# Kernel optimization log

Measured on AMD Instinct MI355X. Metric: run time of the kernel, lower is better.

The kernel has to match this reference:

```python
import math
import jax
import jax.numpy as jnp
from jax import lax

D_MODEL = 1024
BATCH = 16
SEQ = 2048
DEPTH = 4

GRID_W = 64
CTX_LEN = 256
N_MIXERS = 4
N_A = (DEPTH + 3) // N_MIXERS
N_B = (DEPTH + 2) // N_MIXERS
N_C = (DEPTH + 1) // N_MIXERS
N_D = DEPTH // N_MIXERS
EPS = 1e-6
ROPE_THETA = 10000.0
Q_BLOCK = 128

D_RNN = 1280
RG_BLOCKS = 8
RG_BW = D_RNN // RG_BLOCKS
RG_CONV = 4
RG_CONV_LEFT = 2
RG_C = 8.0

NA_HEADS = 16
NA_DH = D_MODEL // NA_HEADS
NA_KR = 8
NA_KC = 16

GQA_HEADS = 16
GQA_KV = 4
GQA_GROUP = GQA_HEADS // GQA_KV
GQA_DH = D_MODEL // GQA_HEADS

DIFF_HEADS = 8
DIFF_DH = D_MODEL // (2 * DIFF_HEADS)

D_FF = 2816
FFN_CONV = 3


def rmsnorm(x, g):
    xf = x.astype(jnp.float32)
    y = xf * lax.rsqrt(jnp.mean(xf * xf, axis=-1, keepdims=True) + EPS)
    return (y * g).astype(x.dtype)


def modulate(z, shift, scale):
    return z * (1.0 + scale) + shift


def dwconv(x, w, b, left):
    K, L = w.shape[0], x.shape[1]
    xp = jnp.pad(x, ((0, 0), (left, K - 1 - left), (0, 0)))
    y = b + w[0] * xp[:, 0:L]
    for k in range(1, K):
        y = y + w[k] * xp[:, k:k + L]
    return y


def axial_rope(L, dh):
    t = jnp.arange(L)
    row = (t // GRID_W).astype(jnp.float32)
    col = (t % GRID_W).astype(jnp.float32)
    n = dh // 4
    inv = ROPE_THETA ** (-jnp.arange(n, dtype=jnp.float32) / n)
    ang = jnp.concatenate([row[:, None] * inv, col[:, None] * inv], axis=-1)
    return jnp.cos(ang), jnp.sin(ang)


def apply_rope(x, cos, sin):
    x1, x2 = jnp.split(x, 2, axis=-1)
    return jnp.concatenate([x1 * cos - x2 * sin, x1 * sin + x2 * cos], axis=-1).astype(x.dtype)


def softmax_attend(q, k, v, scale):
    s = jnp.einsum('bkgqd,bksd->bkgqs', q, k).astype(jnp.float32) * scale
    p = jax.nn.softmax(s, axis=-1).astype(v.dtype)
    return jnp.einsum('bkgqs,bksd->bkgqd', p, v)


def over_query_blocks(fn, q, q_axis, out_axis):
    L = q.shape[q_axis]
    nb = L // Q_BLOCK
    qb = q.reshape(q.shape[:q_axis] + (nb, Q_BLOCK) + q.shape[q_axis + 1:])
    o = lax.map(fn, jnp.moveaxis(qb, q_axis, 0))
    o = jnp.moveaxis(o, 0, out_axis)
    return o.reshape(o.shape[:out_axis] + (L,) + o.shape[out_axis + 2:])


def block_diag_linear(x, w, b):
    xb = x.reshape(x.shape[:-1] + (RG_BLOCKS, RG_BW))
    return jnp.einsum('blnj,njk->blnk', xb, w).reshape(x.shape) + b


def rglru_coeffs(xr, wa, ba, wx, bx, lam):
    xf = xr.astype(jnp.float32)
    r = jax.nn.sigmoid(block_diag_linear(xf, wa, ba))
    i = jax.nn.sigmoid(block_diag_linear(xf, wx, bx))
    log_a = -RG_C * r * jax.nn.softplus(-lam.astype(jnp.float32))
    return jnp.exp(log_a), jnp.sqrt(-jnp.expm1(2.0 * log_a)) * (i * xf)


def linear_scan(a, b, h0, reverse):
    def combine(e1, e2):
        a1, b1 = e1
        a2, b2 = e2
        return a1 * a2, a2 * b1 + b2
    a_cum, h = lax.associative_scan(combine, (a, b), reverse=reverse, axis=1)
    return h if h0 is None else h + a_cum * h0[:, None]


def rglru_mixer(zl, zc, w_in, conv_w, conv_b, wa, ba, wx, bx, lam, w_out, need_ctx):
    def branches(z):
        g, xr = jnp.split(z @ w_in, 2, axis=-1)
        return jax.nn.gelu(g), dwconv(xr, conv_w, conv_b, RG_CONV_LEFT)
    gl, xl = branches(zl)
    gc, xc = branches(zc)
    lat_states, ctx_states = [], []
    for d in range(2):
        rev = d == 1
        a_c, b_c = rglru_coeffs(xc, wa[d], ba[d], wx[d], bx[d], lam[d])
        s_c = linear_scan(a_c, b_c, None, rev)
        h0 = s_c[:, 0] if rev else s_c[:, -1]
        a_l, b_l = rglru_coeffs(xl, wa[d], ba[d], wx[d], bx[d], lam[d])
        lat_states.append(linear_scan(a_l, b_l, h0, rev))
        ctx_states.append(s_c)
    y_lat = (gl * (lat_states[0] + lat_states[1])) @ w_out
    y_ctx = (gc * (ctx_states[0] + ctx_states[1])) @ w_out if need_ctx else None
    return y_lat, y_ctx


def na_mixer(zl, zc, w_in, rpb, w_out, need_ctx):
    B, S, _ = zl.shape
    rows = S // GRID_W
    kr = min(NA_KR, rows)
    scale = NA_DH ** -0.5

    def heads(z):
        q, k, v = jnp.split(z @ w_in, 3, axis=-1)
        sh = lambda t: t.reshape(z.shape[0], z.shape[1], NA_HEADS, NA_DH).transpose(0, 2, 1, 3)
        return sh(q), sh(k), sh(v)

    ql, kl, vl = heads(zl)
    qc, kc, vc = heads(zc)
    grid = lambda t: t.reshape(B, NA_HEADS, rows, GRID_W, NA_DH)
    qg, kg, vg = grid(ql), grid(kl), grid(vl)

    cols = jnp.arange(GRID_W)
    col_start = jnp.clip(cols - NA_KC // 2, 0, GRID_W - NA_KC)
    col_in = (cols[None, :] >= col_start[:, None]) & (cols[None, :] < col_start[:, None] + NA_KC)
    col_idx = jnp.clip(cols[None, :] - cols[:, None] + NA_KC - 1, 0, 2 * NA_KC - 2)
    row_start = jnp.clip(jnp.arange(rows) - kr // 2, 0, rows - kr)

    def row_block(r):
        rs = row_start[r]
        qb = lax.dynamic_index_in_dim(qg, r, axis=2, keepdims=False)
        kb = lax.dynamic_slice_in_dim(kg, rs, kr, axis=2)
        vb = lax.dynamic_slice_in_dim(vg, rs, kr, axis=2)
        dr = rs + jnp.arange(kr) - r + NA_KR - 1
        bias = rpb[:, dr][:, :, col_idx].transpose(0, 2, 1, 3)
        s = jnp.einsum('bhqd,bhrkd->bhqrk', qb, kb).astype(jnp.float32) * scale + bias
        s = jnp.where(col_in[:, None, :], s, -jnp.inf)
        s_ctx = jnp.einsum('bhqd,bhcd->bhqc', qb, kc).astype(jnp.float32) * scale
        p = jax.nn.softmax(jnp.concatenate([s.reshape(B, NA_HEADS, GRID_W, kr * GRID_W), s_ctx], axis=-1), axis=-1).astype(vb.dtype)
        p_lat = p[..., :kr * GRID_W].reshape(B, NA_HEADS, GRID_W, kr, GRID_W)
        return jnp.einsum('bhqrk,bhrkd->bhqd', p_lat, vb) + jnp.einsum('bhqc,bhcd->bhqd', p[..., kr * GRID_W:], vc)

    o = lax.map(row_block, jnp.arange(rows))
    y_lat = o.transpose(1, 0, 3, 2, 4).reshape(B, S, D_MODEL) @ w_out
    y_ctx = None
    if need_ctx:
        oc = softmax_attend(qc[:, :, None], kc, vc, scale)[:, :, 0]
        y_ctx = oc.transpose(0, 2, 1, 3).reshape(B, zc.shape[1], D_MODEL) @ w_out
    return y_lat, y_ctx


def gqa_mixer(zl, zc, w_in, q_norm, k_norm, w_out, need_ctx):
    scale = GQA_DH ** -0.5
    cos, sin = axial_rope(zl.shape[1], GQA_DH)

    def heads(z):
        B, L, _ = z.shape
        q, k, v = jnp.split(z @ w_in, [GQA_HEADS * GQA_DH, (GQA_HEADS + GQA_KV) * GQA_DH], axis=-1)
        q = rmsnorm(q.reshape(B, L, GQA_KV, GQA_GROUP, GQA_DH), q_norm).transpose(0, 2, 3, 1, 4)
        k = rmsnorm(k.reshape(B, L, GQA_KV, GQA_DH), k_norm).transpose(0, 2, 1, 3)
        v = v.reshape(B, L, GQA_KV, GQA_DH).transpose(0, 2, 1, 3)
        return q, k, v

    def merge(o):
        return o.transpose(0, 3, 1, 2, 4).reshape(o.shape[0], o.shape[3], D_MODEL) @ w_out

    ql, kl, vl = heads(zl)
    qc, kc, vc = heads(zc)
    ql, kl = apply_rope(ql, cos, sin), apply_rope(kl, cos, sin)
    k_all = jnp.concatenate([kl, kc], axis=2)
    v_all = jnp.concatenate([vl, vc], axis=2)
    ol = over_query_blocks(lambda qb: softmax_attend(qb, k_all, v_all, scale), ql, 3, 3)
    y_ctx = merge(softmax_attend(qc, kc, vc, scale)) if need_ctx else None
    return merge(ol), y_ctx


def diff_mixer(zl, zc, w_in, lq1, lk1, lq2, lk2, subln_g, w_out, lambda_init, need_ctx):
    scale = DIFF_DH ** -0.5
    cos, sin = axial_rope(zl.shape[1], DIFF_DH)
    f32 = jnp.float32
    lam = (jnp.exp(jnp.sum(lq1.astype(f32) * lk1.astype(f32)))
           - jnp.exp(jnp.sum(lq2.astype(f32) * lk2.astype(f32))) + lambda_init)

    def heads(z):
        B, L, _ = z.shape
        q, k, v = jnp.split(z @ w_in, 3, axis=-1)
        q = q.reshape(B, L, DIFF_HEADS, 2, DIFF_DH).transpose(0, 2, 3, 1, 4)
        k = k.reshape(B, L, DIFF_HEADS, 2, DIFF_DH).transpose(0, 2, 3, 1, 4)
        v = v.reshape(B, L, DIFF_HEADS, 2 * DIFF_DH).transpose(0, 2, 1, 3)
        return q, k, v

    def attend(q, k, v):
        s = jnp.einsum('bhiqd,bhikd->bhiqk', q, k).astype(f32) * scale
        p = jax.nn.softmax(s, axis=-1)
        a = (p[:, :, 0] - lam * p[:, :, 1]).astype(v.dtype)
        return jnp.einsum('bhqk,bhkd->bhqd', a, v)

    def merge(o):
        o = rmsnorm(o, subln_g) * (1.0 - lambda_init)
        return o.transpose(0, 2, 1, 3).reshape(o.shape[0], o.shape[2], D_MODEL) @ w_out

    ql, kl, vl = heads(zl)
    qc, kc, vc = heads(zc)
    ql, kl = apply_rope(ql, cos, sin), apply_rope(kl, cos, sin)
    k_all = jnp.concatenate([kl, kc], axis=3)
    v_all = jnp.concatenate([vl, vc], axis=2)
    ol = over_query_blocks(lambda qb: attend(qb, k_all, v_all), ql, 3, 2)
    y_ctx = merge(attend(qc, kc, vc)) if need_ctx else None
    return merge(ol), y_ctx


def conv_ffn(z, w_up, conv_w, conv_b, w_down):
    u = dwconv(z @ w_up, conv_w, conv_b, FFN_CONV // 2)
    g, v = jnp.split(u, 2, axis=-1)
    return (jax.nn.silu(g) * v) @ w_down


def setup_inputs(seed: int = 0) -> dict:
    key = jax.random.key(seed)
    ks = iter(jax.random.split(key, 40))
    f32 = jnp.float32
    D = D_MODEL

    def nrm(shape, scale):
        return jax.random.normal(next(ks), shape, f32) * scale

    def gain(shape):
        return 1.0 + nrm(shape, 0.05)

    u = jax.random.uniform(next(ks), (N_A, 2, D_RNN), f32, 0.9, 0.999)
    return {
        'x': nrm((BATCH, SEQ, D), 1.0),
        'c': nrm((BATCH, D), 1.0),
        'ctx': nrm((BATCH, CTX_LEN, D), 1.0),
        'c_ctx': nrm((D,), 1.0),
        'mod_w': nrm((DEPTH, D, 6 * D), 0.5 * D ** -0.5),
        'mod_b': nrm((DEPTH, 6 * D), 0.02),
        'norm1_g': gain((DEPTH, D)),
        'norm2_g': gain((DEPTH, D)),
        'rg_w_in': nrm((N_A, D, 2 * D_RNN), D ** -0.5),
        'rg_conv_w': nrm((N_A, RG_CONV, D_RNN), RG_CONV ** -0.5),
        'rg_conv_b': nrm((N_A, D_RNN), 0.02),
        'rg_wa': nrm((N_A, 2, RG_BLOCKS, RG_BW, RG_BW), RG_BW ** -0.5),
        'rg_ba': nrm((N_A, 2, D_RNN), 0.02),
        'rg_wx': nrm((N_A, 2, RG_BLOCKS, RG_BW, RG_BW), RG_BW ** -0.5),
        'rg_bx': nrm((N_A, 2, D_RNN), 0.02),
# ... rest of the reference not shown
```

## Files before the change

### kernel.hip

```cpp
#include <hip/hip_runtime.h>
#include <hip/hip_cooperative_groups.h>
#include <hip/hip_bf16.h>
#include <cmath>
#include <cstdio>
#include <cstdint>
namespace cg = cooperative_groups;
namespace pg8 {
#define PG8_LAS __attribute__((address_space(3)))
typedef unsigned short bf16_t;
typedef short bf16x8 __attribute__((ext_vector_type(8)));
typedef float f32x4 __attribute__((ext_vector_type(4)));
typedef unsigned u32x4 __attribute__((ext_vector_type(4)));
constexpr int BM = 256, BK = 64, HALF = 128, HTB = HALF * BK * 2  , STAGE_BYTES = 8 * HTB, NXCD = 8, WGM = 8;

__host__ __device__ __forceinline__ int lds_byte(int r, int c) { const int st = (r >> 4) * 2 + (c >> 5), rr = r & 15, cc = c & 31, ob = rr * 64 + cc * 2; return st * 1024 + (ob ^ (((ob >> 9) & 1) << 5)); }
__host__ __device__ __forceinline__ void stage_rc(int b, int& R, int& C) { const int st = b / 1024, sb = b % 1024, swz = sb ^ (((sb >> 9) & 1) << 5); R = (st >> 1) * 16 + swz / 64; C = (st & 1) * 32 + (swz % 64) / 2; }
__host__ __device__ __forceinline__ int perm32(int rho) { const int n = rho >> 4, i = rho & 15; return 8 * (i >> 2) + 4 * n + (i & 3); }

struct Unit { int pm, pn; };
struct Gemm { const bf16_t* A; const bf16_t* Bt; int M, N, K, lda, ldb, kdiv, kmul; };

struct StaticOrder {
    int nM, nN, nwg, G, c;
    __host__ __device__ void init(int M, int N, int G_, int c_) { nM = M / BM; nN = N / BM; nwg = nM * nN; G = G_; c = c_; }
// ... 256 lines not shown
            PG8_LDB(B0, 0, 0); PG8_SCHED; PG8_LDA(At, 0, 0); PG8_STAGE(PG8_SA(1, 1), a1 + hstepA, voffA);
            PG8_WAIT_L(8); PG8_BAR; PG8_WAIT_L(0); PG8_MMA(0, 0, At, B0); PG8_BAR; PG8_SCHED;
            PG8_LDB(B1, 0, 1); PG8_STAGE(PG8_SB(0, 0), b2, voffB);
            PG8_BAR; PG8_WAIT_L(0); PG8_MMA(0, 1, At, B1); PG8_BAR;
            PG8_LDA(At, 0, 1); PG8_STAGE(PG8_SA(0, 0), a2, voffA);
            PG8_BAR; PG8_WAIT_L(0); PG8_MMA(1, 0, At, B0); PG8_BAR; PG8_SCHED;
            PG8_STAGE(PG8_SB(0, 1), b2 + hstepB, voffB);
            PG8_WAIT_V(6); PG8_BAR; PG8_MMA(1, 1, At, B1); PG8_BAR;
            PG8_LDB(B0, 1, 0); PG8_SCHED; PG8_LDA(At, 1, 0); PG8_STAGE(PG8_SA(0, 1), a2 + hstepA, voffA);
            PG8_WAIT_L(8); PG8_BAR; PG8_WAIT_L(0); PG8_MMA(0, 0, At, B0); PG8_BAR; PG8_SCHED;
            PG8_LDB(B1, 1, 1); PG8_STAGE(PG8_SB(1, 0), b3, voffB);
            PG8_BAR; PG8_WAIT_L(0); PG8_MMA(0, 1, At, B1); PG8_BAR;
            PG8_LDA(At, 1, 1); PG8_STAGE(PG8_SA(1, 0), a3, voffA);
            PG8_BAR; PG8_WAIT_L(0); PG8_MMA(1, 0, At, B0); PG8_BAR; PG8_SCHED;
            PG8_STAGE(PG8_SB(1, 1), b3 + hstepB, voffB);
            PG8_WAIT_V(6); PG8_BAR; PG8_MMA(1, 1, At, B1); PG8_BAR;
            }
        }
        if constexpr (ALIGN_EPI) { if (wr == 0) PG8_BAR; }
        if constexpr (!Epi::AFTER_DRAIN) { E(acc, cur, wr, wc, fr, fq); S.done(cur); }
        if (!has_next) break;
#pragma unroll
        for (int a = 0; a < 2; ++a)
#pragma unroll
            for (int b = 0; b < 2; ++b)
#pragma unroll
                for (int m = 0; m < 4; ++m)
#pragma unroll
                    for (int n = 0; n < 2; ++n) acc[a][b][m][n] = (f32x4){0.f, 0.f, 0.f, 0.f};
        cur = nxt; cA = nA; cB = nB; ++ui;
        if constexpr (ALIGN_EPI) { if (wr == 1) PG8_BAR; }
    }
    PG8_WAIT_V(0);
    if constexpr (!ALIGN_EPI) { if (wr == 0) PG8_BAR; }
    PG8_BAR;
    if constexpr (Epi::AFTER_DRAIN) { E.fused(acc, cur, wr, wc, fr, fq, lds, wid, lane); S.done(cur); }
#undef PG8_SA
#undef PG8_SB
#undef PG8_STAGE
#undef PG8_LDA
#undef PG8_LDB
#undef PG8_MMA
#undef PG8_WAIT_V
#undef PG8_WAIT_L
#undef PG8_BAR
#undef PG8_SCHED
}
}


namespace attn_body {
using bf16=__hip_bfloat16;
using bf16x8=__attribute__((ext_vector_type(8)))short;
using s16x4=__attribute__((ext_vector_type(4)))short;
using f32x16=__attribute__((ext_vector_type(16)))float;
using u32x4=__attribute__((ext_vector_type(4)))unsigned;
constexpr int D=64;
constexpr int NW=8,QBLK=32,QB=QBLK*NW,KVBLK=64;
__device__ __forceinline__ int crow(int r,int hi){return (r&3)+8*(r>>2)+4*hi;}
#define SBAR() __builtin_amdgcn_sched_barrier(0)
__device__ __forceinline__ void cmask(f32x16&p0,f32x16&p1,int jb,int qrel,int hi){
  const float NEG=-INFINITY; int kb=64*jb+4*hi;
  #pragma unroll
  for(int r=0;r<16;++r){int kv=kb+(r&3)+8*(r>>2); if(kv>qrel)p0[r]=NEG; if(kv+32>qrel)p1[r]=NEG;}
}


typedef __attribute__((address_space(3))) const char* lds_cptr0;
constexpr int NA_TAB=86016;
__device__ __forceinline__ void na_mask(f32x16&p0,f32x16&p1,int t,int qrow,int qcol,int hi,int ws0,lds_cptr0 tabp,float mhat){
  if(t<4){
    #pragma unroll
    for(int r=0;r<16;++r){p0[r]-=mhat;p1[r]-=mhat;}
    return; }
  const float NEG=-INFINITY; const int kr=ws0+(t-4);
  int rs=qrow-4; rs=rs<0?0:(rs>24?24:rs);
  if(kr<rs||kr>=rs+8){
    #pragma unroll
    for(int r=0;r<16;++r){p0[r]=NEG;p1[r]=NEG;}
    return; }
  int cs=qcol-8; cs=cs<0?0:(cs>48?48:cs);
  const unsigned tbase=(unsigned)(unsigned long)tabp+4u*(unsigned)((kr-qrow+7)*32+(15-qcol));
  #pragma unroll
  for(int g=0;g<8;++g){ float bv[2]; unsigned ad[2];
    #pragma unroll
    for(int k=0;k<2;++k){ const int r=2*g+k; const int kc=4*hi+(r&3)+8*(r>>2);
      const bool ok0=(unsigned)(kc-cs)<16u, ok1=(unsigned)(kc+32-cs)<16u;
      ad[k]=tbase+4u*(unsigned)(ok0?kc:(ok1?kc+32:cs)); }
    asm volatile("ds_read_b32 %0, %2\n\tds_read_b32 %1, %3\n\ts_waitcnt lgkmcnt(0)":"=&v"(bv[0]),"=&v"(bv[1]):"v"(ad[0]),"v"(ad[1]):"memory");
    #pragma unroll
    for(int k=0;k<2;++k){ const int r=2*g+k; const int kc=4*hi+(r&3)+8*(r>>2);
      const bool ok0=(unsigned)(kc-cs)<16u, ok1=(unsigned)(kc+32-cs)<16u; const float b=bv[k]-mhat;
      p0[r]=ok0?p0[r]+b:NEG; p1[r]=ok1?p1[r]+b:NEG; } }
}
constexpr int NSLOT=3, SLOTB=8192;
constexpr int LDS_K=0, LDS_V=NSLOT*SLOTB, LDS_WS=2*NSLOT*SLOTB, LDS_OST=LDS_WS+NW*64*4, LDS_BYTES=LDS_OST+NW*4096;
constexpr float C2=0.125f*1.4426950408889634f;
__device__ __forceinline__ void glds16(const void*gsrc,unsigned lds_dst){unsigned keep;
  asm volatile("s_mov_b32 %0, m0\n\ts_mov_b32 m0, %2\n\ts_nop 0\n\tglobal_load_lds_dwordx4 %1, off\n\ts_mov_b32 m0, %0":"=&s"(keep):"v"(gsrc),"s"(lds_dst):"memory");}
__device__ __forceinline__ float max3f(float a,float b,float c){float r;asm("v_max3_f32 %0, %1, %2, %3":"=v"(r):"v"(a),"v"(b),"v"(c));return r;}
__device__ __forceinline__ float max2f(float a,float b){float r;asm("v_max_f32_e32 %0, %1, %2":"=v"(r):"v"(a),"v"(b));return r;}
__device__ __forceinline__ float fadd_s(float a,float b){float r;asm("v_add_f32_e32 %0, %1, %2":"=v"(r):"v"(a),"v"(b));return r;}
__device__ __forceinline__ float fsub_s(float a,float b){float r;asm("v_sub_f32_e32 %0, %1, %2":"=v"(r):"v"(a),"v"(b));return r;}
typedef float f32x2_t __attribute__((ext_vector_type(2))); typedef __bf16 bf16x2_t __attribute__((ext_vector_type(2)));
__device__ __forceinline__ unsigned cvtpk_s(float lo,float hi){f32x2_t v={lo,hi};bf16x2_t b=__builtin_convertvector(v,bf16x2_t);return __builtin_bit_cast(unsigned,b);}
#define WAIT_BAR(N) asm volatile("s_waitcnt vmcnt(" #N ") lgkmcnt(0)\n\ts_barrier":::"memory")

__device__ __forceinline__ void qkt(f32x16&p0,f32x16&p1,const char*Kslot,const bf16x8*qr,const f32x16&negm,int r32,int hi){
  const char*kb=Kslot+hi*1024+r32*16;
  #pragma unroll
  for(int d0=0;d0<4;++d0){
    const bf16x8 b0=*reinterpret_cast<const bf16x8*>(kb+d0*2048);
    const bf16x8 b1=*reinterpret_cast<const bf16x8*>(kb+d0*2048+512);
    if(d0==0){p0=__builtin_amdgcn_mfma_f32_32x32x16_bf16(b0,qr[0],negm,0,0,0);p1=__builtin_amdgcn_mfma_f32_32x32x16_bf16(b1,qr[0],negm,0,0,0);}
    else{p0=__builtin_amdgcn_mfma_f32_32x32x16_bf16(b0,qr[d0],p0,0,0,0);p1=__builtin_amdgcn_mfma_f32_32x32x16_bf16(b1,qr[d0],p1,0,0,0);}}
}
typedef __attribute__((address_space(3))) const char* lds_cptr;
typedef short v4i16_t __attribute__((ext_vector_type(4)));
__device__ __forceinline__ void kload8(bf16x8*kf,lds_cptr kp){
  kf[0]=*(const __attribute__((address_space(3))) bf16x8*)(kp);      kf[1]=*(const __attribute__((address_space(3))) bf16x8*)(kp+512);
  kf[2]=*(const __attribute__((address_space(3))) bf16x8*)(kp+2048); kf[3]=*(const __attribute__((address_space(3))) bf16x8*)(kp+2560);
  kf[4]=*(const __attribute__((address_space(3))) bf16x8*)(kp+4096); kf[5]=*(const __attribute__((address_space(3))) bf16x8*)(kp+4608);
  kf[6]=*(const __attribute__((address_space(3))) bf16x8*)(kp+6144); kf[7]=*(const __attribute__((address_space(3))) bf16x8*)(kp+6656);
}
__device__ __forceinline__ void kload2(bf16x8*kf,lds_cptr kp,int j){ kf[2*j]=*(const __attribute__((address_space(3))) bf16x8*)(kp+j*2048); kf[2*j+1]=*(const __attribute__((address_space(3))) bf16x8*)(kp+j*2048+512); }
__device__ __forceinline__ s16x4 vtr(lds_cptr p){ return __builtin_bit_cast(s16x4,__builtin_amdgcn_ds_read_tr16_b64_v4i16((__attribute__((address_space(3))) v4i16_t*)p)); }
__device__ __forceinline__ float rowmax(const f32x16&p0,const f32x16&p1){
  float a=max3f(p0[0],p0[1],p1[0]),b=max3f(p0[2],p0[3],p1[1]);a=max3f(a,p1[2],p1[3]);
  #pragma unroll
  for(int r=4;r<16;r+=4){a=max3f(a,p0[r],p0[r+1]);b=max3f(b,p0[r+2],p0[r+3]);a=max3f(a,p1[r],p1[r+1]);b=max3f(b,p1[r+2],p1[r+3]);}
  const float m=max2f(a,b);
  auto rr=__builtin_amdgcn_permlane32_swap(__float_as_uint(m),__float_as_uint(m),false,false);
  return max2f(__uint_as_float(rr[0]),__uint_as_float(rr[1]));
}
__device__ __forceinline__ void pv(f32x16*o,int vb,bf16x8 pa0,bf16x8 pa1,bf16x8 pa2,bf16x8 pa3){
  #pragma unroll
  for(int d0=0;d0<2;++d0){s16x4 lo[4],hi[4];
    #pragma unroll
    for(int ks=0;ks<4;++ks){
      asm volatile("ds_read_b64_tr_b16 %0,%1 offset:%c2":"=&v"(lo[ks]):"v"(vb),"i"(d0*4096+ks*1024):"memory");
      asm volatile("ds_read_b64_tr_b16 %0,%1 offset:%c2":"=&v"(hi[ks]):"v"(vb),"i"(d0*4096+ks*1024+512):"memory");}
    asm volatile("s_waitcnt lgkmcnt(0)":::"memory");SBAR();
    #define PK(k) (bf16x8){lo[k][0],lo[k][1],lo[k][2],lo[k][3],hi[k][0],hi[k][1],hi[k][2],hi[k][3]}
    o[d0]=__builtin_amdgcn_mfma_f32_32x32x16_bf16(pa0,PK(0),o[d0],0,0,0);
    o[d0]=__builtin_amdgcn_mfma_f32_32x32x16_bf16(pa1,PK(1),o[d0],0,0,0);
    o[d0]=__builtin_amdgcn_mfma_f32_32x32x16_bf16(pa2,PK(2),o[d0],0,0,0);
    o[d0]=__builtin_amdgcn_mfma_f32_32x32x16_bf16(pa3,PK(3),o[d0],0,0,0);
    #undef PK
  }
}

#ifndef ATTN_STORE16
#define ATTN_STORE16(p,v) (*(u32x4*)(p)=(v))
#endif
template<int QP,int KVP,int OP,bool MASK,int THRL> __device__ __forceinline__ void attn_unit(const bf16*Qw0,const bf16*__restrict__ Kh,const bf16*__restrict__ Vh,bf16*Ow0,const int NT,const int nt1,const long jrows,char*shm,const int na_r0,const int na_ws0){
  int tid_=threadIdx.x; asm volatile("":"+v"(tid_)); const int tid=tid_,lane=tid&63,r32=lane&31,hi=lane>>5; const int wid=__builtin_amdgcn_readfirstlane(tid>>6);
  const bf16*Qw=Qw0+(long)(wid*QBLK)*QP;
  const unsigned lds0=(unsigned)(uintptr_t)shm;
  float*wsf=(float*)(shm+LDS_WS)+wid*64;
  const bf16*ksrc=Kh+(long)lane*KVP+wid*8;
  const bf16*vsrc=Vh+(long)(16*(wid&3)+(lane>>2))*KVP+(wid>>2)*32+(lane&3)*8;
  const unsigned kdst=lds0+LDS_K+wid*1024, vdst=lds0+LDS_V+wid*1024;
  #define TOFF(t) (((long)(t)*KVBLK+(((t)>=nt1)?jrows:0L))*KVP)
  #define DMA_K(t,slot) glds16(ksrc+TOFF(t),(unsigned)__builtin_amdgcn_readfirstlane(kdst+(slot)))
  #define DMA_V(t,slot) glds16(vsrc+TOFF(t),(unsigned)__builtin_amdgcn_readfirstlane(vdst+(slot)))
  const int vb0=(int)(lds0+LDS_V)+((lane>>4)&1)*32+(lane&3)*8+(4*hi+((lane&15)>>2))*64;
  const char*Kbase=shm+LDS_K; bf16x8 kf[8];
  const lds_cptr shm3=(lds_cptr)shm; const lds_cptr kp0=shm3+LDS_K+hi*1024+r32*16; const lds_cptr vp0=shm3+LDS_V+((lane>>4)&1)*32+(lane&3)*8+(4*hi+((lane&15)>>2))*64;
  DMA_K(0,0);DMA_V(0,0);DMA_K(1,SLOTB);
  bf16x8 qr[4];
  #pragma unroll
  for(int d0=0;d0<4;++d0)qr[d0]=*reinterpret_cast<const bf16x8*>(&Qw[(long)r32*QP+d0*16+hi*8]);
  float mhat=0.f,l_reg=0.f;f32x16 o[2];o[0]=f32x16{};o[1]=f32x16{};f32x16 negm=f32x16{}; if constexpr(!MASK){ float zz_; asm volatile("v_mov_b32 %0, 0":"=v"(zz_)); _Pragma("unroll") for(int r=0;r<16;++r)negm[r]=zz_; asm volatile("":"+v"(negm)); }
  const int na_qrow=na_r0+(wid>>1), na_qcol=(wid&1)*32+r32;
// ... 201 lines not shown
    transpose_weight(a.in[I_FFDN] + (size_t)l * DFF * D, DFF, D, wdn, RowId(), scr, gw, ngw, lane);
}

__device__ __forceinline__ void mods_phase(KArgs& a, LAS unsigned char* lds, int tid, int wave, int lane) {
    LAS float* sT = (LAS float*)lds;
    LAS float* red = (LAS float*)(lds + 81920);
    for (int i = tid; i < 17 * 1024; i += NTHREADS) { const int r = i >> 10, k = i & 1023; const float v = r < 16 ? a.in[I_C][r * 1024 + k] : a.in[I_CCTX][k]; sT[k * 20 + r] = v * sigmoidf_(v); }
    __syncthreads();
    float* mods = (float*)(a.ws + WS_MODS);
    for (int item = blockIdx.x; item < 4 * 96; item += gridDim.x) {
        const int l = item / 96, n0 = (item % 96) * 64;
        const float* W = a.in[I_MODW] + (size_t)l * D * 6144 + n0 + lane;
        float acc[17];
#pragma unroll
        for (int r = 0; r < 17; ++r) acc[r] = 0.f;
        const int kb = wave * 128;
        for (int k8 = 0; k8 < 128; k8 += 16) {
            float w[16];
#pragma unroll
            for (int i = 0; i < 16; ++i) w[i] = W[(size_t)(kb + k8 + i) * 6144];
#pragma unroll
            for (int i = 0; i < 16; ++i) { const LAS float* s = sT + (kb + k8 + i) * 20;
                const f32x4 s0 = *(const LAS f32x4*)s, s1 = *(const LAS f32x4*)(s + 4), s2 = *(const LAS f32x4*)(s + 8), s3 = *(const LAS f32x4*)(s + 12); const float s4 = s[16];
#pragma unroll
                for (int e = 0; e < 4; ++e) { acc[e] += s0[e] * w[i]; acc[4 + e] += s1[e] * w[i]; acc[8 + e] += s2[e] * w[i]; acc[12 + e] += s3[e] * w[i]; }
                acc[16] += s4 * w[i]; }
        }
#pragma unroll
        for (int r = 0; r < 17; ++r) red[(wave * 17 + r) * 64 + lane] = acc[r];
        __syncthreads();
        for (int o = tid; o < 17 * 64; o += NTHREADS) { const int r = o >> 6, cidx = o & 63; float s = 0.f;
#pragma unroll
            for (int w8 = 0; w8 < 8; ++w8) s += red[(w8 * 17 + r) * 64 + cidx];
            mods[((size_t)l * 17 + r) * 6144 + n0 + cidx] = s + a.in[I_MODB][l * 6144 + n0 + cidx]; }
        __syncthreads();
    }
    float* rope = (float*)(a.ws + WS_ROPE);
    for (int i = blockIdx.x * NTHREADS + tid; i < 2048 * 32; i += gridDim.x * NTHREADS) { const int t = i >> 5, j = i & 31; const float pos = (float)(j < 16 ? (t >> 6) : (t & 63));
        const float inv = powf(10000.0f, -(float)(j & 15) / 16.0f); const float ang = pos * inv; rope[i] = cosf(ang); rope[2048 * 32 + i] = sinf(ang); }
}

__device__ __forceinline__ void norm_phase(const float* xl, const float* xc, const float* g, const float* shift, const float* scale, bf16_t* Z, int nrows, int gw, int ngw, int lane) {
    for (int m = gw; m < nrows; m += ngw) {
        const float* xr = m < ML ? xl + (size_t)m * D : xc + (size_t)(m - ML) * D; const int mr = m < ML ? (m >> 11) : 16;
        f32x4 v[4]; float ss = 0.f;
#pragma unroll
        for (int j = 0; j < 4; ++j) { v[j] = *(const f32x4*)(xr + 4 * lane + 256 * j); ss += (v[j].x * v[j].x + v[j].y * v[j].y) + (v[j].z * v[j].z + v[j].w * v[j].w); }
        const float ri = rsqrtf(wave_sum(ss) * (1.0f / D) + 1e-6f);
#pragma unroll
        for (int j = 0; j < 4; ++j) { const int c = 4 * lane + 256 * j; const f32x4 gv = *(const f32x4*)(g + c), sh = *(const f32x4*)(shift + (size_t)mr * 6144 + c), sc = *(const f32x4*)(scale + (size_t)mr * 6144 + c);
            const f32x4 o = v[j] * ri * gv * (sc + 1.0f) + sh; u32x2 w; w.x = pk2(o.x, o.y); w.y = pk2(o.z, o.w); *(u32x2*)(Z + (size_t)m * D + c) = w; }
    }
}
__device__ __forceinline__ void final_norm_phase(float* x, const float* g, int gw, int ngw, int lane) {
    for (int m = gw; m < ML; m += ngw) { float* xr = x + (size_t)m * D; f32x4 v[4]; float ss = 0.f;
#pragma unroll
        for (int j = 0; j < 4; ++j) { v[j] = *(const f32x4*)(xr + 4 * lane + 256 * j); ss += (v[j].x * v[j].x + v[j].y * v[j].y) + (v[j].z * v[j].z + v[j].w * v[j].w); }
        const float ri = rsqrtf(wave_sum(ss) * (1.0f / D) + 1e-6f);
#pragma unroll
        for (int j = 0; j < 4; ++j) { const int c = 4 * lane + 256 * j; *(f32x4*)(xr + c) = v[j] * ri * *(const f32x4*)(g + c); } }
}

__device__ __forceinline__ void rg_conv_phase(const bf16_t* XR, bf16_t* XCV, const float* cw, const float* cb, int gtid, int ngt) {
    for (int it = gtid; it < MT * 160; it += ngt) { const int m = it / 160, c8 = (it % 160) * 8;
        int t, L; if (m < ML) { t = m & 2047; L = SEQ; } else { t = (m - ML) & 255; L = CTX; }
        float o[8];
#pragma unroll
        for (int e = 0; e < 8; ++e) o[e] = cb[c8 + e];
#pragma unroll
        for (int k = 0; k < 4; ++k) { const int tt = t + k - 2; if (tt < 0 || tt >= L) continue;
            const u32x4 w = *(const u32x4*)(XR + (size_t)(m + k - 2) * DRNN + c8); const float* wk = cw + k * DRNN + c8;
            o[0] += wk[0] * bflo(w.x); o[1] += wk[1] * bfhi(w.x); o[2] += wk[2] * bflo(w.y); o[3] += wk[3] * bfhi(w.y); o[4] += wk[4] * bflo(w.z); o[5] += wk[5] * bfhi(w.z); o[6] += wk[6] * bflo(w.w); o[7] += wk[7] * bfhi(w.w); }
        u32x4 r; r.x = pk2(o[0], o[1]); r.y = pk2(o[2], o[3]); r.z = pk2(o[4], o[5]); r.w = pk2(o[6], o[7]);
        *(u32x4*)(XCV + (size_t)m * DRNN + c8) = r; }
}
__device__ __forceinline__ int chain_row(int b, int d, int p) { if (p < CTX) return ML + b * CTX + (d ? CTX - 1 - p : p); const int t = p - CTX; return b * SEQ + (d ? SEQ - 1 - t : t); }
__device__ __forceinline__ void rg_ab(float ra, float ri, float x, float ba, float bx, float sp, float& a, float& b) {
    const float r = sigmoidf_(ra + ba), ig = sigmoidf_(ri + bx); const float l2 = r * sp; a = exp2f(l2);
    const float x2 = 1.3862943611198906f * l2;
    const float om = x2 > -0.125f ? -x2 * (1.0f + x2 * (0.5f + x2 * (0.16666667f + x2 * (0.041666668f + x2 * 0.0083333338f)))) : 1.0f - __expf(x2);
    b = __builtin_amdgcn_sqrtf(om) * (ig * x);
}
__device__ __forceinline__ float rg_sp(float lam) { const float z = __expf(-lam); const float sp = z < 0.25f ? z * (1.0f - z * (0.5f - z * (0.33333334f - z * (0.25f - z * (0.2f - z * (0.16666667f - z * 0.14285715f)))))) : __logf(1.0f + z); return -8.0f * 1.4426950408889634f * sp; }
__device__ __forceinline__ void rg_scan1_phase(const bf16_t* RA0, const bf16_t* RI0, const bf16_t* RA1, const bf16_t* RI1, const bf16_t* XCV, const float* bap, const float* bxp, const float* lamp, float* CAR, int gtid, int ngt) {
    for (int it = gtid; it < NB * 2 * 36 * 640; it += ngt) { const int cp = it % 640, cc = (it / 640) % 36, d = (it / (640 * 36)) & 1, b = it / (640 * 36 * 2);
        const bf16_t* RA = d ? RA1 : RA0; const bf16_t* RI = d ? RI1 : RI0;
        const float ba0 = bap[d * 1280 + 2 * cp], ba1 = bap[d * 1280 + 2 * cp + 1], bx0 = bxp[d * 1280 + 2 * cp], bx1 = bxp[d * 1280 + 2 * cp + 1], sp0 = rg_sp(lamp[d * 1280 + 2 * cp]), sp1 = rg_sp(lamp[d * 1280 + 2 * cp + 1]);
        float p0 = 1.f, p1 = 1.f, s0 = 0.f, s1 = 0.f;
#pragma unroll 4
        for (int i = 0; i < 64; ++i) { const size_t off = (size_t)chain_row(b, d, cc * 64 + i) * DRNN + 2 * cp; const unsigned aw = *(const unsigned*)(RA + off), iw = *(const unsigned*)(RI + off), xw = *(const unsigned*)(XCV + off);
            float a0, b0, a1, b1; rg_ab(bflo(aw), bflo(iw), bflo(xw), ba0, bx0, sp0, a0, b0); rg_ab(bfhi(aw), bfhi(iw), bfhi(xw), ba1, bx1, sp1, a1, b1);
            p0 *= a0; p1 *= a1; s0 = a0 * s0 + b0; s1 = a1 * s1 + b1; }
        *(f32x4*)(CAR + ((size_t)((b * 2 + d) * 36 + cc) * 640 + cp) * 4) = (f32x4){p0, s0, p1, s1}; }
}
__device__ __forceinline__ void rg_scan2_phase(const bf16_t* RA0, bf16_t* RI0, const bf16_t* RA1, const bf16_t* RI1, const bf16_t* XCV, const float* bap, const float* bxp, const float* lamp, const float* CAR, bf16_t* Gb, int gtid, int ngt) {
    for (int it = gtid; it < NB * 36 * 640; it += ngt) { const int cp = it % 640, tc = (it / 640) % 36, b = it / (640 * 36);
        const int row0 = tc < 4 ? ML + b * CTX + 64 * tc : b * SEQ + 64 * (tc - 4);
        const int cf = tc;
        const int cbk = tc < 4 ? 3 - tc : 4 + (31 - (tc - 4));
        float h0 = 0.f, h1 = 0.f;
        for (int c = 0; c < cf; ++c) { const f32x4 ps = *(const f32x4*)(CAR + ((size_t)((b * 2 + 0) * 36 + c) * 640 + cp) * 4); h0 = ps.x * h0 + ps.y; h1 = ps.z * h1 + ps.w; }
        { const float ba0 = bap[2 * cp], ba1 = bap[2 * cp + 1], bx0 = bxp[2 * cp], bx1 = bxp[2 * cp + 1], sp0 = rg_sp(lamp[2 * cp]), sp1 = rg_sp(lamp[2 * cp + 1]);
#pragma unroll 4
        for (int i = 0; i < 64; ++i) { const size_t off = (size_t)(row0 + i) * DRNN + 2 * cp; const unsigned aw = *(const unsigned*)(RA0 + off), iw = *(const unsigned*)(RI0 + off), xw = *(const unsigned*)(XCV + off);
            float a0, b0, a1, b1; rg_ab(bflo(aw), bflo(iw), bflo(xw), ba0, bx0, sp0, a0, b0); rg_ab(bfhi(aw), bfhi(iw), bfhi(xw), ba1, bx1, sp1, a1, b1);
            h0 = a0 * h0 + b0; h1 = a1 * h1 + b1; *(unsigned*)(RI0 + off) = pk2(h0, h1); } }
        h0 = 0.f; h1 = 0.f;
        for (int c = 0; c < cbk; ++c) { const f32x4 ps = *(const f32x4*)(CAR + ((size_t)((b * 2 + 1) * 36 + c) * 640 + cp) * 4); h0 = ps.x * h0 + ps.y; h1 = ps.z * h1 + ps.w; }
        asm volatile("s_waitcnt vmcnt(0)" ::: "memory");
        { const float ba0 = bap[1280 + 2 * cp], ba1 = bap[1280 + 2 * cp + 1], bx0 = bxp[1280 + 2 * cp], bx1 = bxp[1280 + 2 * cp + 1], sp0 = rg_sp(lamp[1280 + 2 * cp]), sp1 = rg_sp(lamp[1280 + 2 * cp + 1]);
#pragma unroll 4
        for (int i = 63; i >= 0; --i) { const size_t off = (size_t)(row0 + i) * DRNN + 2 * cp; const unsigned aw = *(const unsigned*)(RA1 + off), iw = *(const unsigned*)(RI1 + off), xw = *(const unsigned*)(XCV + off);
            float a0, b0, a1, b1; rg_ab(bflo(aw), bflo(iw), bflo(xw), ba0, bx0, sp0, a0, b0); rg_ab(bfhi(aw), bfhi(iw), bfhi(xw), ba1, bx1, sp1, a1, b1);
            h0 = a0 * h0 + b0; h1 = a1 * h1 + b1;
            const unsigned fw = *(const unsigned*)(RI0 + off), gwd = *(const unsigned*)(Gb + off);
            *(unsigned*)(Gb + off) = pk2(bflo(gwd) * (bflo(fw) + h0), bfhi(gwd) * (bfhi(fw) + h1)); } }
    }
}

__device__ __forceinline__ void diff_combine_phase(bf16_t* O0, const bf16_t* O1, const float* sg, float lamv, float post, int gw, int ngw, int lane) {
    for (int m = gw; m < ML; m += ngw) { const size_t off = (size_t)m * D + 16 * lane; float v[16];
#pragma unroll
        for (int h = 0; h < 2; ++h) { const u32x4 a = *(const u32x4*)(O0 + off + 8 * h), bq = *(const u32x4*)(O1 + off + 8 * h);
            v[8 * h + 0] = bflo(a.x) - lamv * bflo(bq.x); v[8 * h + 1] = bfhi(a.x) - lamv * bfhi(bq.x); v[8 * h + 2] = bflo(a.y) - lamv * bflo(bq.y); v[8 * h + 3] = bfhi(a.y) - lamv * bfhi(bq.y);
            v[8 * h + 4] = bflo(a.z) - lamv * bflo(bq.z); v[8 * h + 5] = bfhi(a.z) - lamv * bfhi(bq.z); v[8 * h + 6] = bflo(a.w) - lamv * bflo(bq.w); v[8 * h + 7] = bfhi(a.w) - lamv * bfhi(bq.w); }
        float ss = 0.f;
#pragma unroll
        for (int e = 0; e < 16; ++e) ss += v[e] * v[e];
        ss += __shfl_xor(ss, 1); ss += __shfl_xor(ss, 2); ss += __shfl_xor(ss, 4);
        const float ri = rsqrtf(ss * (1.0f / 128.0f) + 1e-6f) * post; const float* gp = sg + 16 * (lane & 7);
#pragma unroll
        for (int h = 0; h < 2; ++h) { u32x4 o; o.x = pk2(v[8 * h + 0] * ri * gp[8 * h + 0], v[8 * h + 1] * ri * gp[8 * h + 1]); o.y = pk2(v[8 * h + 2] * ri * gp[8 * h + 2], v[8 * h + 3] * ri * gp[8 * h + 3]);
            o.z = pk2(v[8 * h + 4] * ri * gp[8 * h + 4], v[8 * h + 5] * ri * gp[8 * h + 5]); o.w = pk2(v[8 * h + 6] * ri * gp[8 * h + 6], v[8 * h + 7] * ri * gp[8 * h + 7]); *(u32x4*)(O0 + off + 8 * h) = o; } }
}

__device__ __forceinline__ void ffn_edge_phase(const float* EDGE, bf16_t* H, const float* cw, const float* cb, int gtid, int ngt) {
    for (int it = gtid; it < NB * 7 * 22 * 128; it += ngt) { const int s = it & 127, pn = (it >> 7) % 22, bd = (it >> 7) / 22, b = bd / 7, j = bd % 7; const int pa = 8 * b + j, pb = pa + 1;
        float cvA[2], cvB[2];
#pragma unroll
        for (int bj = 0; bj < 2; ++bj) { const int sc = 128 * bj + s, wcol = bj * DFF + 128 * pn + s;
            const float a254 = EDGE[((size_t)(pa * 4 + 2) * 22 + pn) * 256 + sc], a255 = EDGE[((size_t)(pa * 4 + 3) * 22 + pn) * 256 + sc], b0 = EDGE[((size_t)(pb * 4 + 0) * 22 + pn) * 256 + sc], b1 = EDGE[((size_t)(pb * 4 + 1) * 22 + pn) * 256 + sc];
            const float w0 = cw[wcol], w1 = cw[5632 + wcol], w2 = cw[2 * 5632 + wcol], bv = cb[wcol];
            cvA[bj] = bv + w0 * a254 + w1 * a255 + w2 * b0; cvB[bj] = bv + w0 * a255 + w1 * b0 + w2 * b1; }
        H[(size_t)(pa * 256 + 255) * DFF + 128 * pn + s] = (bf16_t)f2bf(cvA[0] * sigmoidf_(cvA[0]) * cvA[1]);
        H[(size_t)(pb * 256) * DFF + 128 * pn + s] = (bf16_t)f2bf(cvB[0] * sigmoidf_(cvB[0]) * cvB[1]); }
}

typedef attn_body::bf16 abf;
template <int MODE> __device__ __forceinline__ void attention_phase(KArgs& a, char* lds, int vcu, int tid) {
    unsigned char* ws = a.ws;
    const abf* Q = (const abf*)(ws + WS_Q); const abf* K = (const abf*)(ws + WS_K); const abf* V = (const abf*)(ws + WS_V); abf* O = (abf*)(ws + WS_O); abf* O1 = (abf*)(ws + WS_O1);
    constexpr int NLU = MODE == 2 ? 256 : 128, NCU = MODE == 2 ? 0 : 16, NPB = NLU + NCU;
    const int xcd = vcu >> 5, j = vcu & 31;
    for (int k = j; k < 2 * NPB; k += 32) {
        const int b = 2 * xcd + k / NPB, rem = k % NPB;
        if (rem < NLU) {
            const int hp = rem >> 3, qb = rem & 7; const size_t qrow = (size_t)b * SEQ + qb * 256, kv0 = (size_t)b * KVR;
            if constexpr (MODE == 0) {
                const int r0 = 4 * qb; int rs = r0 - 4; rs = rs < 0 ? 0 : rs; const int ws0 = rs > 20 ? 20 : rs;
                { LAS float* tab = (LAS float*)((LAS char*)lds + attn_body::NA_TAB); const float* rp = a.in[I_NARPB] + hp * 15 * 31;
                  int t2 = threadIdx.x; asm volatile("" : "+v"(t2));
                  if (t2 < 480) { const int dr = t2 >> 5, dc = t2 & 31; tab[t2] = dc < 31 ? rp[dr * 31 + dc] * 1.4426950408889634f : 0.f; } }
                attn_body::attn_unit<1024, 1024, 1024, true, 8>(Q + qrow * D + hp * 64, K + (kv0 + SEQ) * 1024 + hp * 64, V + (kv0 + SEQ) * 1024 + hp * 64, O + qrow * D + hp * 64, 16, 4, (long)(ws0 - 4) * 64 - SEQ, lds, r0, ws0);
            } else if constexpr (MODE == 1) {
                attn_body::attn_unit<1024, 256, 1024, false, 8>(Q + qrow * D + hp * 64, K + kv0 * 256 + (hp >> 2) * 64, V + kv0 * 256 + (hp >> 2) * 64, O + qrow * D + hp * 64, 36, 36, 0L, lds, 0, 0);
            } else {
                const int h = hp >> 2, i = (hp >> 1) & 1, vh = hp & 1;
                attn_body::attn_unit<1024, 1024, 1024, false, 8>(Q + qrow * D + h * 128 + i * 64, K + kv0 * 1024 + h * 128 + i * 64, V + kv0 * 1024 + h * 128 + vh * 64, (i ? O1 : O) + qrow * D + h * 128 + vh * 64, 36, 36, 0L, lds, 0, 0);
            }
        } else {
            const int hp = rem - NLU; const size_t qrow = (size_t)ML + (size_t)b * CTX, kv0 = (size_t)b * KVR + SEQ;
            if constexpr (MODE == 0) attn_body::attn_unit<1024, 1024, 1024, false, 8>(Q + qrow * D + hp * 64, K + kv0 * 1024 + hp * 64, V + kv0 * 1024 + hp * 64, O + qrow * D + hp * 64, 4, 4, 0L, lds, 0, 0);
            else if constexpr (MODE == 1) attn_body::attn_unit<1024, 256, 1024, false, 8>(Q + qrow * D + hp * 64, K + kv0 * 256 + (hp >> 2) * 64, V + kv0 * 256 + (hp >> 2) * 64, O + qrow * D + hp * 64, 4, 4, 0L, lds, 0, 0);
        }
    }
}

typedef unsigned gu32;
#define XB_TMO      128
#define XB_XCNT(j)  (256  + 64 * (j))
#define XB_XSUB(j)  (1280 + 64 * (j))
#define XB_XGEN(j)  (2304 + 64 * (j))
#define XB_TOP      3328
#define XB_TOPGEN   3392
#define XCD_BAR_WORDS 3456
#define XB_SPIN_CAP (1u << 18)

__device__ __forceinline__ unsigned xb_ld(unsigned* p)              { return __hip_atomic_load(p, __ATOMIC_RELAXED, __HIP_MEMORY_SCOPE_AGENT); }
__device__ __forceinline__ unsigned xb_add(unsigned* p, unsigned v) { return __hip_atomic_fetch_add(p, v, __ATOMIC_RELAXED, __HIP_MEMORY_SCOPE_AGENT); }
__device__ __forceinline__ unsigned xb_xcc_id() { return (unsigned)__builtin_amdgcn_s_getreg((3 << 11) | 20) & 0xFu; }
#define XB_SPIN(cond, bar) do { unsigned _sp = 0; while (cond) { __builtin_amdgcn_s_sleep(1); \
    if ((++_sp & 255u) == 0u) { if (xb_ld(&(bar)[XB_TMO])) break; if (_sp > XB_SPIN_CAP) { atomicAdd(&(bar)[XB_TMO], 1u); break; } } } } while (0)

struct XcdBarrier {
    unsigned* bar; unsigned x;
    volatile LAS unsigned* st;
};

__device__ __forceinline__ XcdBarrier xcd_barrier_post(unsigned* bar, volatile LAS unsigned* st) {
// ... 222 lines not shown
```

Baseline: 7.131 ms.

## Vectorize RG-LRU scan to 8 channels per thread with finer carry chunks

```diff
diff --git a/kernel.hip b/kernel.hip
--- a/kernel.hip
+++ b/kernel.hip
@@ -362,14 +362,15 @@
   int cs=qcol-8; cs=cs<0?0:(cs>48?48:cs);
   const unsigned tbase=(unsigned)(unsigned long)tabp+4u*(unsigned)((kr-qrow+7)*32+(15-qcol));
   #pragma unroll
-  for(int g=0;g<8;++g){ float bv[2]; unsigned ad[2];
+  for(int g=0;g<4;++g){ float bv[4]; unsigned ad[4];
     #pragma unroll
-    for(int k=0;k<2;++k){ const int r=2*g+k; const int kc=4*hi+(r&3)+8*(r>>2);
+    for(int k=0;k<4;++k){ const int r=4*g+k; const int kc=4*hi+(r&3)+8*(r>>2);
       const bool ok0=(unsigned)(kc-cs)<16u, ok1=(unsigned)(kc+32-cs)<16u;
       ad[k]=tbase+4u*(unsigned)(ok0?kc:(ok1?kc+32:cs)); }
-    asm volatile("ds_read_b32 %0, %2\n\tds_read_b32 %1, %3\n\ts_waitcnt lgkmcnt(0)":"=&v"(bv[0]),"=&v"(bv[1]):"v"(ad[0]),"v"(ad[1]):"memory");
+    asm volatile("ds_read_b32 %0, %4\n\tds_read_b32 %1, %5\n\tds_read_b32 %2, %6\n\tds_read_b32 %3, %7\n\ts_waitcnt lgkmcnt(0)"
+                 :"=&v"(bv[0]),"=&v"(bv[1]),"=&v"(bv[2]),"=&v"(bv[3]):"v"(ad[0]),"v"(ad[1]),"v"(ad[2]),"v"(ad[3]):"memory");
     #pragma unroll
-    for(int k=0;k<2;++k){ const int r=2*g+k; const int kc=4*hi+(r&3)+8*(r>>2);
+    for(int k=0;k<4;++k){ const int r=4*g+k; const int kc=4*hi+(r&3)+8*(r>>2);
       const bool ok0=(unsigned)(kc-cs)<16u, ok1=(unsigned)(kc+32-cs)<16u; const float b=bv[k]-mhat;
       p0[r]=ok0?p0[r]+b:NEG; p1[r]=ok1?p1[r]+b:NEG; } }
 }
@@ -737,39 +738,58 @@
     b = __builtin_amdgcn_sqrtf(om) * (ig * x);
 }
 __device__ __forceinline__ float rg_sp(float lam) { const float z = __expf(-lam); const float sp = z < 0.25f ? z * (1.0f - z * (0.5f - z * (0.33333334f - z * (0.25f - z * (0.2f - z * (0.16666667f - z * 0.14285715f)))))) : __logf(1.0f + z); return -8.0f * 1.4426950408889634f * sp; }
+__device__ __forceinline__ void rg_unpack8(const u32x4 w, float* v) { v[0] = bflo(w.x); v[1] = bfhi(w.x); v[2] = bflo(w.y); v[3] = bfhi(w.y); v[4] = bflo(w.z); v[5] = bfhi(w.z); v[6] = bflo(w.w); v[7] = bfhi(w.w); }
+__device__ __forceinline__ void rg_consts8(const float* bap, const float* bxp, const float* lamp, int idx, float* ba, float* bx, float* sp) {
+#pragma unroll
+    for (int h = 0; h < 2; ++h) { const f32x4 a = *(const f32x4*)(bap + idx + 4 * h), x = *(const f32x4*)(bxp + idx + 4 * h), l = *(const f32x4*)(lamp + idx + 4 * h);
+#pragma unroll
+        for (int e = 0; e < 4; ++e) { ba[4 * h + e] = a[e]; bx[4 * h + e] = x[e]; sp[4 * h + e] = rg_sp(l[e]); } }
+}
 __device__ __forceinline__ void rg_scan1_phase(const bf16_t* RA0, const bf16_t* RI0, const bf16_t* RA1, const bf16_t* RI1, const bf16_t* XCV, const float* bap, const float* bxp, const float* lamp, float* CAR, int gtid, int ngt) {
-    for (int it = gtid; it < NB * 2 * 36 * 640; it += ngt) { const int cp = it % 640, cc = (it / 640) % 36, d = (it / (640 * 36)) & 1, b = it / (640 * 36 * 2);
+    for (int it = gtid; it < NB * 2 * 72 * 160; it += ngt) { const int cg = it % 160, cc = (it / 160) % 72, d = (it / (160 * 72)) & 1, b = it / (160 * 72 * 2);
         const bf16_t* RA = d ? RA1 : RA0; const bf16_t* RI = d ? RI1 : RI0;
-        const float ba0 = bap[d * 1280 + 2 * cp], ba1 = bap[d * 1280 + 2 * cp + 1], bx0 = bxp[d * 1280 + 2 * cp], bx1 = bxp[d * 1280 + 2 * cp + 1], sp0 = rg_sp(lamp[d * 1280 + 2 * cp]), sp1 = rg_sp(lamp[d * 1280 + 2 * cp + 1]);
-        float p0 = 1.f, p1 = 1.f, s0 = 0.f, s1 = 0.f;
+        float ba[8], bx[8], sp[8]; rg_consts8(bap, bxp, lamp, d * 1280 + 8 * cg, ba, bx, sp);
+        int rbase; if (cc < 8) rbase = ML + b * CTX + (d ? CTX - 1 - cc * 32 : cc * 32); else { const int p0 = (cc - 8) * 32; rbase = b * SEQ + (d ? SEQ - 1 - p0 : p0); }
+        const int step = d ? -1 : 1;
+        float p[8], sv[8];
+#pragma unroll
+        for (int e = 0; e < 8; ++e) { p[e] = 1.f; sv[e] = 0.f; }
 #pragma unroll 4
-        for (int i = 0; i < 64; ++i) { const size_t off = (size_t)chain_row(b, d, cc * 64 + i) * DRNN + 2 * cp; const unsigned aw = *(const unsigned*)(RA + off), iw = *(const unsigned*)(RI + off), xw = *(const unsigned*)(XCV + off);
-            float a0, b0, a1, b1; rg_ab(bflo(aw), bflo(iw), bflo(xw), ba0, bx0, sp0, a0, b0); rg_ab(bfhi(aw), bfhi(iw), bfhi(xw), ba1, bx1, sp1, a1, b1);
-            p0 *= a0; p1 *= a1; s0 = a0 * s0 + b0; s1 = a1 * s1 + b1; }
-        *(f32x4*)(CAR + ((size_t)((b * 2 + d) * 36 + cc) * 640 + cp) * 4) = (f32x4){p0, s0, p1, s1}; }
+        for (int i = 0; i < 32; ++i) { const size_t off = (size_t)(rbase + step * i) * DRNN + 8 * cg;
+            float ra[8], ri[8], xv[8]; rg_unpack8(*(const u32x4*)(RA + off), ra); rg_unpack8(*(const u32x4*)(RI + off), ri); rg_unpack8(*(const u32x4*)(XCV + off), xv);
+#pragma unroll
+            for (int e = 0; e < 8; ++e) { float a, bb; rg_ab(ra[e], ri[e], xv[e], ba[e], bx[e], sp[e], a, bb); p[e] *= a; sv[e] = a * sv[e] + bb; } }
+        float* cp = CAR + ((size_t)((b * 2 + d) * 72 + cc) * 160 + cg) * 16;
+        *(f32x4*)(cp) = (f32x4){p[0], p[1], p[2], p[3]}; *(f32x4*)(cp + 4) = (f32x4){p[4], p[5], p[6], p[7]}; *(f32x4*)(cp + 8) = (f32x4){sv[0], sv[1], sv[2], sv[3]}; *(f32x4*)(cp + 12) = (f32x4){sv[4], sv[5], sv[6], sv[7]}; }
+}
+__device__ __forceinline__ void rg_fold8(const float* CAR, int b, int d, int ncar, int cg, float* h) {
+#pragma unroll
+    for (int e = 0; e < 8; ++e) h[e] = 0.f;
+    for (int c = 0; c < ncar; ++c) { const float* cp = CAR + ((size_t)((b * 2 + d) * 72 + c) * 160 + cg) * 16; const f32x4 p0 = *(const f32x4*)cp, p1 = *(const f32x4*)(cp + 4), s0 = *(const f32x4*)(cp + 8), s1 = *(const f32x4*)(cp + 12);
+#pragma unroll
+        for (int e = 0; e < 4; ++e) { h[e] = p0[e] * h[e] + s0[e]; h[4 + e] = p1[e] * h[4 + e] + s1[e]; } }
 }
 __device__ __forceinline__ void rg_scan2_phase(const bf16_t* RA0, bf16_t* RI0, const bf16_t* RA1, const bf16_t* RI1, const bf16_t* XCV, const float* bap, const float* bxp, const float* lamp, const float* CAR, bf16_t* Gb, int gtid, int ngt) {
-    for (int it = gtid; it < NB * 36 * 640; it += ngt) { const int cp = it % 640, tc = (it / 640) % 36, b = it / (640 * 36);
+    for (int it = gtid; it < NB * 36 * 160; it += ngt) { const int cg = it % 160, tc = (it / 160) % 36, b = it / (160 * 36);
         const int row0 = tc < 4 ? ML + b * CTX + 64 * tc : b * SEQ + 64 * (tc - 4);
-        const int cf = tc;
-        const int cbk = tc < 4 ? 3 - tc : 4 + (31 - (tc - 4));
-        float h0 = 0.f, h1 = 0.f;
-        for (int c = 0; c < cf; ++c) { const f32x4 ps = *(const f32x4*)(CAR + ((size_t)((b * 2 + 0) * 36 + c) * 640 + cp) * 4); h0 = ps.x * h0 + ps.y; h1 = ps.z * h1 + ps.w; }
-        { const float ba0 = bap[2 * cp], ba1 = bap[2 * cp + 1], bx0 = bxp[2 * cp], bx1 = bxp[2 * cp + 1], sp0 = rg_sp(lamp[2 * cp]), sp1 = rg_sp(lamp[2 * cp + 1]);
+        const int cbk = tc < 4 ? 3 - tc : 4 + (35 - tc);
+        float h[8], ba[8], bx[8], sp[8];
+        rg_fold8(CAR, b, 0, 2 * tc, cg, h); rg_consts8(bap, bxp, lamp, 8 * cg, ba, bx, sp);
 #pragma unroll 4
-        for (int i = 0; i < 64; ++i) { const size_t off = (size_t)(row0 + i) * DRNN + 2 * cp; const unsigned aw = *(const unsigned*)(RA0 + off), iw = *(const unsigned*)(RI0 + off), xw = *(const unsigned*)(XCV + off);
-            float a0, b0, a1, b1; rg_ab(bflo(aw), bflo(iw), bflo(xw), ba0, bx0, sp0, a0, b0); rg_ab(bfhi(aw), bfhi(iw), bfhi(xw), ba1, bx1, sp1, a1, b1);
-            h0 = a0 * h0 + b0; h1 = a1 * h1 + b1; *(unsigned*)(RI0 + off) = pk2(h0, h1); } }
-        h0 = 0.f; h1 = 0.f;
-        for (int c = 0; c < cbk; ++c) { const f32x4 ps = *(const f32x4*)(CAR + ((size_t)((b * 2 + 1) * 36 + c) * 640 + cp) * 4); h0 = ps.x * h0 + ps.y; h1 = ps.z * h1 + ps.w; }
+        for (int i = 0; i < 64; ++i) { const size_t off = (size_t)(row0 + i) * DRNN + 8 * cg;
+            float ra[8], ri[8], xv[8]; rg_unpack8(*(const u32x4*)(RA0 + off), ra); rg_unpack8(*(const u32x4*)(RI0 + off), ri); rg_unpack8(*(const u32x4*)(XCV + off), xv);
+#pragma unroll
+            for (int e = 0; e < 8; ++e) { float a, bb; rg_ab(ra[e], ri[e], xv[e], ba[e], bx[e], sp[e], a, bb); h[e] = a * h[e] + bb; }
+            u32x4 o; o.x = pk2(h[0], h[1]); o.y = pk2(h[2], h[3]); o.z = pk2(h[4], h[5]); o.w = pk2(h[6], h[7]); *(u32x4*)(RI0 + off) = o; }
+        rg_fold8(CAR, b, 1, 2 * cbk, cg, h); rg_consts8(bap, bxp, lamp, 1280 + 8 * cg, ba, bx, sp);
         asm volatile("s_waitcnt vmcnt(0)" ::: "memory");
-        { const float ba0 = bap[1280 + 2 * cp], ba1 = bap[1280 + 2 * cp + 1], bx0 = bxp[1280 + 2 * cp], bx1 = bxp[1280 + 2 * cp + 1], sp0 = rg_sp(lamp[1280 + 2 * cp]), sp1 = rg_sp(lamp[1280 + 2 * cp + 1]);
 #pragma unroll 4
-        for (int i = 63; i >= 0; --i) { const size_t off = (size_t)(row0 + i) * DRNN + 2 * cp; const unsigned aw = *(const unsigned*)(RA1 + off), iw = *(const unsigned*)(RI1 + off), xw = *(const unsigned*)(XCV + off);
-            float a0, b0, a1, b1; rg_ab(bflo(aw), bflo(iw), bflo(xw), ba0, bx0, sp0, a0, b0); rg_ab(bfhi(aw), bfhi(iw), bfhi(xw), ba1, bx1, sp1, a1, b1);
-            h0 = a0 * h0 + b0; h1 = a1 * h1 + b1;
-            const unsigned fw = *(const unsigned*)(RI0 + off), gwd = *(const unsigned*)(Gb + off);
-            *(unsigned*)(Gb + off) = pk2(bflo(gwd) * (bflo(fw) + h0), bfhi(gwd) * (bfhi(fw) + h1)); } }
+        for (int i = 63; i >= 0; --i) { const size_t off = (size_t)(row0 + i) * DRNN + 8 * cg;
+            float ra[8], ri[8], xv[8], hf[8], gv[8]; rg_unpack8(*(const u32x4*)(RA1 + off), ra); rg_unpack8(*(const u32x4*)(RI1 + off), ri); rg_unpack8(*(const u32x4*)(XCV + off), xv);
+            rg_unpack8(*(const u32x4*)(RI0 + off), hf); rg_unpack8(*(const u32x4*)(Gb + off), gv);
+#pragma unroll
+            for (int e = 0; e < 8; ++e) { float a, bb; rg_ab(ra[e], ri[e], xv[e], ba[e], bx[e], sp[e], a, bb); h[e] = a * h[e] + bb; gv[e] *= hf[e] + h[e]; }
+            u32x4 o; o.x = pk2(gv[0], gv[1]); o.y = pk2(gv[2], gv[3]); o.z = pk2(gv[4], gv[5]); o.w = pk2(gv[6], gv[7]); *(u32x4*)(Gb + off) = o; }
     }
 }
 
```

After: 6.929 ms. -2.8%, faster.
